# Kernel tuning notes

Hardware: AMD Instinct MI355X
Metric: run time of the kernel (lower is better)

The kernel has to match this reference:

```python
"""Hybrid autoregressive decoder trunk: 4 interleaved layers.

Layer i uses token mixer (i mod 3): 0 = forgetting attention (FoX),
1 = short gated convolution (LFM2-style), 2 = RG-LRU recurrent block (Griffin).
Every layer is a macaron sandwich: half-step SwiGLU FFN -> token mixer -> half-step
SwiGLU FFN. Each sub-layer is pre- and post-RMSNormed (sandwich norm) and modulated
by adaLN shift / scale / gate computed from the per-sequence conditioning vector c.

Inputs:  x (BATCH, SEQ, D_MODEL), c (BATCH, D_MODEL), plus parameters.
Output:  (BATCH, SEQ, D_MODEL).
"""
import jax, jax.numpy as jnp
from jax import lax

D_MODEL = 1024
BATCH = 8
SEQ = 2048
DEPTH = 4

N_MIXERS = 3
N_SUB = 3
FFN_RES_WEIGHT = 0.5
D_FF = 2816
RMS_EPS = 1e-6
FOX_HEADS = 16
FOX_HEAD_DIM = D_MODEL // FOX_HEADS
FOX_BLOCK = 128
SCONV_WIDTH = 3
LRU_WIDTH = D_MODEL
LRU_BLOCKS = 16
LRU_BLOCK_DIM = LRU_WIDTH // LRU_BLOCKS
LRU_CONV_WIDTH = 4
LRU_C = 8.0
N_FOX = len(range(0, DEPTH, N_MIXERS))
N_SCONV = len(range(1, DEPTH, N_MIXERS))
N_LRU = len(range(2, DEPTH, N_MIXERS))


def rmsnorm(x, g):
    x32 = x.astype(jnp.float32)
    y = x32 * lax.rsqrt(jnp.mean(x32 * x32, axis=-1, keepdims=True) + RMS_EPS)
    return y.astype(x.dtype) * g


def causal_depthwise_conv(u, w, b=None):
    k_w, ch = w.shape
    out = lax.conv_general_dilated(
        u, w[:, None, :].astype(u.dtype), window_strides=(1,),
        padding=[(k_w - 1, 0)], dimension_numbers=("NWC", "WIO", "NWC"),
        feature_group_count=ch)
    if b is not None:
        out = out + b
    return out


def swiglu(h, w_in, w_out):
    g, u = jnp.split(h @ w_in, 2, axis=-1)
    return (jax.nn.silu(g) * u) @ w_out


def fox_mixer(h, w_in, b_f, w_out):
    bsz, seq, _ = h.shape
    proj = h @ w_in
    q, k, v, f_logit = jnp.split(proj, [D_MODEL, 2 * D_MODEL, 3 * D_MODEL], axis=-1)
    q = q.reshape(bsz, seq, FOX_HEADS, FOX_HEAD_DIM)
    k = k.reshape(bsz, seq, FOX_HEADS, FOX_HEAD_DIM)
    v = v.reshape(bsz, seq, FOX_HEADS, FOX_HEAD_DIM)
    log_f = jax.nn.log_sigmoid((f_logit + b_f).astype(jnp.float32))
    cum = jnp.cumsum(log_f, axis=1).transpose(0, 2, 1)
    scale = FOX_HEAD_DIM ** -0.5
    outs = []
    for blk in range(seq // FOX_BLOCK):
        s0 = blk * FOX_BLOCK
        s1 = s0 + FOX_BLOCK
        logits = jnp.einsum("bqhd,bkhd->bhqk", q[:, s0:s1], k[:, :s1]).astype(jnp.float32) * scale
        logits = logits + cum[:, :, s0:s1, None] - cum[:, :, None, :s1]
        q_pos = jnp.arange(s0, s1)[:, None]
        k_pos = jnp.arange(s1)[None, :]
        logits = jnp.where(k_pos <= q_pos, logits, -jnp.inf)
        p = jax.nn.softmax(logits, axis=-1).astype(v.dtype)
        outs.append(jnp.einsum("bhqk,bkhd->bqhd", p, v[:, :s1]))
    o = jnp.concatenate(outs, axis=1).reshape(bsz, seq, D_MODEL)
    return o @ w_out


def sconv_mixer(h, w_in, conv_w, w_out):
    b_gate, c_gate, xv = jnp.split(h @ w_in, 3, axis=-1)
    y = b_gate * causal_depthwise_conv(c_gate * xv, conv_w)
    return y @ w_out


def lru_mixer(h, w_in, conv_w, conv_b, w_a, b_a, w_x, b_x, lam, w_out):
    bsz, seq, _ = h.shape
    gate, xb = jnp.split(h @ w_in, 2, axis=-1)
    xb = causal_depthwise_conv(xb, conv_w, conv_b)
    xh = xb.reshape(bsz, seq, LRU_BLOCKS, LRU_BLOCK_DIM)
    r = jax.nn.sigmoid(jnp.einsum("bsni,nij->bsnj", xh, w_a) + b_a).reshape(bsz, seq, LRU_WIDTH)
    i = jax.nn.sigmoid(jnp.einsum("bsni,nij->bsnj", xh, w_x) + b_x).reshape(bsz, seq, LRU_WIDTH)
    log_a = -LRU_C * r.astype(jnp.float32) * jax.nn.softplus(-lam.astype(jnp.float32))
    a = jnp.exp(log_a)
    mult = jnp.sqrt(-jnp.expm1(2.0 * log_a))
    b_term = mult * (i * xb).astype(jnp.float32)

    def combine(left, right):
        a1, b1 = left
        a2, b2 = right
        return a1 * a2, a2 * b1 + b2

    _, hs = lax.associative_scan(combine, (a, b_term), axis=1)
    y = hs.astype(h.dtype) * jax.nn.gelu(gate)
    return y @ w_out


def setup_inputs(seed: int = 0) -> dict:
    key = jax.random.key(seed)
    ks = jax.random.split(key, 24)
    f32 = jnp.float32

    def nrm(k, shape, fan_in):
        return jax.random.normal(k, shape, f32) * (fan_in ** -0.5)

    x = jax.random.normal(ks[0], (BATCH, SEQ, D_MODEL), f32)
    c = jax.random.normal(ks[1], (BATCH, D_MODEL), f32)
    w_cond = nrm(ks[2], (DEPTH, D_MODEL, N_SUB * 3 * D_MODEL), D_MODEL)
    b_cond = 0.02 * jax.random.normal(ks[3], (DEPTH, N_SUB * 3 * D_MODEL), f32)
    norm_pre = 1.0 + 0.05 * jax.random.normal(ks[4], (DEPTH, N_SUB, D_MODEL), f32)
    norm_post = 1.0 + 0.05 * jax.random.normal(ks[5], (DEPTH, N_SUB, D_MODEL), f32)
    w_ffn_in = nrm(ks[6], (DEPTH, 2, D_MODEL, 2 * D_FF), D_MODEL)
    w_ffn_out = nrm(ks[7], (DEPTH, 2, D_FF, D_MODEL), D_FF)
    fox_w_in = nrm(ks[8], (N_FOX, D_MODEL, 3 * D_MODEL + FOX_HEADS), D_MODEL)
    fox_b_f = jax.random.uniform(ks[9], (N_FOX, FOX_HEADS), f32, 1.0, 4.0)
    fox_w_out = nrm(ks[10], (N_FOX, D_MODEL, D_MODEL), D_MODEL)
    sconv_w_in = nrm(ks[11], (N_SCONV, D_MODEL, 3 * D_MODEL), D_MODEL)
    sconv_conv_w = nrm(ks[12], (N_SCONV, SCONV_WIDTH, D_MODEL), SCONV_WIDTH)
    sconv_w_out = nrm(ks[13], (N_SCONV, D_MODEL, D_MODEL), D_MODEL)
    lru_w_in = nrm(ks[14], (N_LRU, D_MODEL, 2 * LRU_WIDTH), D_MODEL)
    lru_conv_w = nrm(ks[15], (N_LRU, LRU_CONV_WIDTH, LRU_WIDTH), LRU_CONV_WIDTH)
    lru_conv_b = 0.02 * jax.random.normal(ks[16], (N_LRU, LRU_WIDTH), f32)
    lru_w_a = nrm(ks[17], (N_LRU, LRU_BLOCKS, LRU_BLOCK_DIM, LRU_BLOCK_DIM), LRU_BLOCK_DIM)
    lru_b_a = 0.02 * jax.random.normal(ks[18], (N_LRU, LRU_BLOCKS, LRU_BLOCK_DIM), f32)
    lru_w_x = nrm(ks[19], (N_LRU, LRU_BLOCKS, LRU_BLOCK_DIM, LRU_BLOCK_DIM), LRU_BLOCK_DIM)
    lru_b_x = 0.02 * jax.random.normal(ks[20], (N_LRU, LRU_BLOCKS, LRU_BLOCK_DIM), f32)
    a_c = jax.random.uniform(ks[21], (N_LRU, LRU_WIDTH), f32, 0.9, 0.999)
    s = a_c ** (1.0 / LRU_C)
    lru_lambda = jnp.log(s) - jnp.log1p(-s)
    lru_w_out = nrm(ks[22], (N_LRU, LRU_WIDTH, D_MODEL), LRU_WIDTH)
    return {
        "x": x, "c": c, "w_cond": w_cond, "b_cond": b_cond,
        "norm_pre": norm_pre, "norm_post": norm_post,
        "w_ffn_in": w_ffn_in, "w_ffn_out": w_ffn_out,
        "fox_w_in": fox_w_in, "fox_b_f": fox_b_f, "fox_w_out": fox_w_out,
        "sconv_w_in": sconv_w_in, "sconv_conv_w": sconv_conv_w, "sconv_w_out": sconv_w_out,
        "lru_w_in": lru_w_in, "lru_conv_w": lru_conv_w, "lru_conv_b": lru_conv_b,
        "lru_w_a": lru_w_a, "lru_b_a": lru_b_a, "lru_w_x": lru_w_x, "lru_b_x": lru_b_x,
        "lru_lambda": lru_lambda, "lru_w_out": lru_w_out,
    }


def reference(x, c, w_cond, b_cond, norm_pre, norm_post, w_ffn_in, w_ffn_out,
              fox_w_in, fox_b_f, fox_w_out, sconv_w_in, sconv_conv_w, sconv_w_out,
              lru_w_in, lru_conv_w, lru_conv_b, lru_w_a, lru_b_a, lru_w_x, lru_b_x,
              lru_lambda, lru_w_out):
    bsz = x.shape[0]
    c_act = jax.nn.silu(c)
    for i in range(DEPTH):
        mod = (c_act @ w_cond[i] + b_cond[i]).reshape(bsz, N_SUB, 3, D_MODEL)
        shift = mod[:, :, 0, None, :]
        scale = mod[:, :, 1, None, :]
        gate = mod[:, :, 2, None, :]

        def pre(h, s):
            return rmsnorm(h, norm_pre[i, s]) * (1.0 + scale[:, s]) + shift[:, s]

        y = swiglu(pre(x, 0), w_ffn_in[i, 0], w_ffn_out[i, 0])
        x = x + FFN_RES_WEIGHT * gate[:, 0] * rmsnorm(y, norm_post[i, 0])

        h = pre(x, 1)
        kind = i % N_MIXERS
        j = i // N_MIXERS
        if kind == 0:
            y = fox_mixer(h, fox_w_in[j], fox_b_f[j], fox_w_out[j])
        elif kind == 1:
            y = sconv_mixer(h, sconv_w_in[j], sconv_conv_w[j], sconv_w_out[j])
        else:
            y = lru_mixer(h, lru_w_in[j], lru_conv_w[j], lru_conv_b[j], lru_w_a[j], lru_b_a[j],
                          lru_w_x[j], lru_b_x[j], lru_lambda[j], lru_w_out[j])
        x = x + gate[:, 1] * rmsnorm(y, norm_post[i, 1])

        y = swiglu(pre(x, 2), w_ffn_in[i, 1], w_ffn_out[i, 1])
        x = x + FFN_RES_WEIGHT * gate[:, 2] * rmsnorm(y, norm_post[i, 2])
    return x
```

## Files before the change

### kernel.hip

```cpp
#include <hip/hip_runtime.h>
#include <hip/hip_cooperative_groups.h>
#include <cstdio>
#include <cstdint>
namespace cg = cooperative_groups;

#define LAS __attribute__((address_space(3)))
typedef unsigned short bf16_t;
typedef short bf16x8 __attribute__((ext_vector_type(8)));
typedef short s16x4 __attribute__((ext_vector_type(4)));
typedef float f32x4 __attribute__((ext_vector_type(4)));
typedef float f32x16 __attribute__((ext_vector_type(16)));
typedef unsigned u32x4 __attribute__((ext_vector_type(4)));
typedef unsigned u32x2 __attribute__((ext_vector_type(2)));

constexpr int D = 1024, NB = 8, SEQ = 2048, M = NB * SEQ, FF = 2816, NLAYER = 4, MODW = 9216;
constexpr int NWAVES = 8, NTHR = 512;
constexpr int LDS_BYTES = 147456;
constexpr int NPH = 42;
constexpr float RMS_EPS = 1e-6f;
constexpr float L2E = 1.4426950408889634f;

constexpr size_t MiB = 1u << 20;
constexpr size_t WS_MOD = 0;
constexpr size_t WS_FL = 2 * MiB;
constexpr size_t WS_WFI = 4 * MiB;
constexpr size_t WS_WFO = 92 * MiB;
constexpr size_t WS_FOXI = 136 * MiB;
constexpr size_t WS_FOXO = 149 * MiB;
constexpr size_t WS_SCI = 153 * MiB;
constexpr size_t WS_SCO = 159 * MiB;
constexpr size_t WS_LRI = 161 * MiB;
constexpr size_t WS_LRO = 165 * MiB;
constexpr size_t WS_XN = 168 * MiB;
constexpr size_t WS_U = 200 * MiB;
constexpr size_t WS_Y = 232 * MiB;
constexpr size_t WS_P = 296 * MiB;
constexpr size_t WS_END = 392 * MiB;

struct Params { const float* in[23]; float* out; unsigned char* ws; int ph_lo, ph_hi; };

__device__ __forceinline__ unsigned f2bf(float f) { unsigned u = __builtin_bit_cast(unsigned, f); return (u + 0x7fffu + ((u >> 16) & 1u)) >> 16; }
__device__ __forceinline__ unsigned pk2(float lo, float hi) { return f2bf(lo) | (f2bf(hi) << 16); }
__device__ __forceinline__ float bf2f(unsigned h) { return __uint_as_float(h << 16); }
__device__ __forceinline__ int crow(int r, int hi) { return (r & 3) + 8 * (r >> 2) + 4 * hi; }
__device__ __forceinline__ float wave_sum(float v) {
#pragma unroll
    for (int o = 1; o < 64; o <<= 1) v += __shfl_xor(v, o);
    return v;
}
#define LDS_WAIT() asm volatile("s_waitcnt lgkmcnt(0)" ::: "memory")

__device__ __forceinline__ void transpose_item(const float* W, int ld, int K, bf16_t* WT, int k0, int n0, int dst_row0, LAS float* scr, int lane) {
#pragma unroll 8
    for (int i = 0; i < 32; ++i) { const int kk = 2 * i + (lane >> 5); scr[kk * 33 + (lane & 31)] = W[(size_t)(k0 + kk) * ld + n0 + (lane & 31)]; }
    LDS_WAIT(); asm volatile("" ::: "memory");
    const int c = lane & 7;
#pragma unroll
    for (int j = 0; j < 4; ++j) { const int n = (lane >> 3) + 8 * j; const LAS float* s = scr + (8 * c) * 33 + n;
        u32x4 o; o.x = pk2(s[0 * 33], s[1 * 33]); o.y = pk2(s[2 * 33], s[3 * 33]); o.z = pk2(s[4 * 33], s[5 * 33]); o.w = pk2(s[6 * 33], s[7 * 33]);
        *(u32x4*)(WT + (size_t)(dst_row0 + n) * K + k0 + 8 * c) = o; }
    LDS_WAIT(); asm volatile("" ::: "memory");
}
__device__ __forceinline__ void transpose_matrix_item(const float* W, int ld, int K, int N, bf16_t* WT, int mode, int item, LAS float* scr, int lane) {
    const int nblk = N / 32, kb = item / nblk, nb = item % nblk, n0 = 32 * nb;
    int dr = n0;
    if (mode == 1) { if (n0 < FF) dr = (n0 >> 7) * 256 + (n0 & 127); else { const int j = n0 - FF; dr = (j >> 7) * 256 + 128 + (j & 127); } }
    transpose_item(W, ld, K, WT, 64 * kb, n0, dr, scr, lane);
}

__device__ __forceinline__ void prologue_phase(const Params& p, LAS unsigned char* lds, int tid, int lane, int wave) {
    unsigned char* ws = p.ws;
    LAS float* cact = (LAS float*)lds;
    LAS float* part = (LAS float*)(lds + 32768);
    for (int i = tid; i < NB * D; i += NTHR) { const float v = p.in[1][i]; cact[i] = v / (1.f + __expf(-v)); }
    __syncthreads();
    float* MOD = (float*)(ws + WS_MOD);
    for (int task = blockIdx.x; task < NLAYER * MODW / 64; task += gridDim.x) {
        const int gc = task * 64, li = gc / MODW, n0 = gc % MODW;
        const float* W = p.in[2] + (size_t)li * D * MODW + n0 + lane;
        float acc[NB];
#pragma unroll
        for (int b = 0; b < NB; ++b) acc[b] = 0.f;
        const int kbeg = wave * 128;
#pragma unroll 8
        for (int k = 0; k < 128; ++k) { const float w = W[(size_t)(kbeg + k) * MODW];
#pragma unroll
            for (int b = 0; b < NB; ++b) acc[b] += w * cact[b * D + kbeg + k]; }
#pragma unroll
        for (int b = 0; b < NB; ++b) part[(wave * NB + b) * 64 + lane] = acc[b];
        __syncthreads();
        { const int b = tid >> 6; float s = 0.f;
#pragma unroll
          for (int w = 0; w < NWAVES; ++w) s += part[(w * NB + b) * 64 + lane];
          MOD[(size_t)(li * NB + b) * MODW + n0 + lane] = s + p.in[3][li * MODW + n0 + lane]; }
        __syncthreads();
    }
    LAS float* scr = (LAS float*)(lds + 49152 + wave * 8448);
    const int gw = blockIdx.x * NWAVES + wave, NGW = gridDim.x * NWAVES;
    constexpr int I_FI = 16 * 176, I_FO = 44 * 32, I_FXI = 16 * 96, I_SQ = 16 * 32, I_LRI = 16 * 64;
    constexpr int E0 = 8 * I_FI, E1 = E0 + 8 * I_FO, E2 = E1 + 2 * I_FXI, E3 = E2 + 2 * I_SQ, E4 = E3 + I_FXI, E5 = E4 + I_SQ, E6 = E5 + I_LRI, E7 = E6 + I_SQ;
    for (int it = gw; it < E7; it += NGW) {
        if (it < E0) { const int m = it / I_FI, r = it % I_FI; transpose_matrix_item(p.in[6] + (size_t)m * D * 2 * FF, 2 * FF, D, 2 * FF, (bf16_t*)(ws + WS_WFI) + (size_t)m * 2 * FF * D, 1, r, scr, lane); }
        else if (it < E1) { const int q = it - E0, m = q / I_FO, r = q % I_FO; transpose_matrix_item(p.in[7] + (size_t)m * FF * D, D, FF, D, (bf16_t*)(ws + WS_WFO) + (size_t)m * D * FF, 0, r, scr, lane); }
        else if (it < E2) { const int q = it - E1, m = q / I_FXI, r = q % I_FXI; transpose_matrix_item(p.in[8] + (size_t)m * D * 3088, 3088, D, 3072, (bf16_t*)(ws + WS_FOXI) + (size_t)m * 3328 * D, 0, r, scr, lane); }
        else if (it < E3) { const int q = it - E2, m = q / I_SQ, r = q % I_SQ; transpose_matrix_item(p.in[10] + (size_t)m * D * D, D, D, D, (bf16_t*)(ws + WS_FOXO) + (size_t)m * D * D, 0, r, scr, lane); }
        else if (it < E4) { transpose_matrix_item(p.in[11], 3072, D, 3072, (bf16_t*)(ws + WS_SCI), 0, it - E3, scr, lane); }
        else if (it < E5) { transpose_matrix_item(p.in[13], D, D, D, (bf16_t*)(ws + WS_SCO), 0, it - E4, scr, lane); }
        else if (it < E6) { transpose_matrix_item(p.in[14], 2048, D, 2048, (bf16_t*)(ws + WS_LRI), 0, it - E5, scr, lane); }
        else { transpose_matrix_item(p.in[22], D, D, D, (bf16_t*)(ws + WS_LRO), 0, it - E6, scr, lane); }
    }
    const int gt = blockIdx.x * NTHR + tid, NGT = gridDim.x * NTHR;
    for (int e = gt; e < 2 * 256 * 128; e += NGT) {
        const int m = e / (256 * 128), r = (e / 128) % 256, kc = e % 128;
        u32x4 o = (u32x4){0u, 0u, 0u, 0u};
        if (r < 16) { const float* W = p.in[8] + (size_t)m * D * 3088 + 3072 + r; const int k = kc * 8;
            o.x = pk2(W[(size_t)(k + 0) * 3088], W[(size_t)(k + 1) * 3088]); o.y = pk2(W[(size_t)(k + 2) * 3088], W[(size_t)(k + 3) * 3088]);
            o.z = pk2(W[(size_t)(k + 4) * 3088], W[(size_t)(k + 5) * 3088]); o.w = pk2(W[(size_t)(k + 6) * 3088], W[(size_t)(k + 7) * 3088]); }
        *(u32x4*)((bf16_t*)(ws + WS_FOXI) + (size_t)m * 3328 * D + (size_t)(3072 + r) * D + kc * 8) = o;
    }
}

__device__ __forceinline__ void thin_phase(const Params& p, int ip, int sp, int in_, int sn, const float* xin, int lane, int wave) {
    const float* MOD = (const float*)(p.ws + WS_MOD);
    const float* Y = (const float*)(p.ws + WS_Y);
    bf16_t* XN = (bf16_t*)(p.ws + WS_XN);
    const int gw = blockIdx.x * NWAVES + wave, NGW = gridDim.x * NWAVES;
    for (int m = gw; m < M; m += NGW) {
        const int b = m >> 11;
        f32x4 x[4];
#pragma unroll
        for (int j = 0; j < 4; ++j) x[j] = *(const f32x4*)(xin + (size_t)m * D + 4 * lane + 256 * j);
        if (ip >= 0) {
            f32x4 y[4]; float ss = 0.f;
#pragma unroll
            for (int j = 0; j < 4; ++j) { y[j] = *(const f32x4*)(Y + (size_t)m * D + 4 * lane + 256 * j); ss += (y[j].x * y[j].x + y[j].y * y[j].y) + (y[j].z * y[j].z + y[j].w * y[j].w); }
            const float rstd = rsqrtf(wave_sum(ss) * (1.f / D) + RMS_EPS) * (sp == 1 ? 1.0f : 0.5f);
            const float* gate = MOD + (size_t)(ip * NB + b) * MODW + sp * 3072 + 2048;
            const float* npost = p.in[5] + (ip * 3 + sp) * D;
#pragma unroll
            for (int j = 0; j < 4; ++j) { const f32x4 g = *(const f32x4*)(gate + 4 * lane + 256 * j), n = *(const f32x4*)(npost + 4 * lane + 256 * j); x[j] = x[j] + g * (y[j] * rstd) * n; }
        }
        if (ip >= 0 || xin != p.out) {
#pragma unroll
            for (int j = 0; j < 4; ++j) *(f32x4*)(p.out + (size_t)m * D + 4 * lane + 256 * j) = x[j];
        }
        if (in_ >= 0) {
            float ss = 0.f;
#pragma unroll
            for (int j = 0; j < 4; ++j) ss += (x[j].x * x[j].x + x[j].y * x[j].y) + (x[j].z * x[j].z + x[j].w * x[j].w);
            const float rstd = rsqrtf(wave_sum(ss) * (1.f / D) + RMS_EPS);
            const float* shift = MOD + (size_t)(in_ * NB + b) * MODW + sn * 3072;
            const float* scale = shift + 1024;
            const float* npre = p.in[4] + (in_ * 3 + sn) * D;
#pragma unroll
            for (int j = 0; j < 4; ++j) { const f32x4 sh = *(const f32x4*)(shift + 4 * lane + 256 * j), sc = *(const f32x4*)(scale + 4 * lane + 256 * j), n = *(const f32x4*)(npre + 4 * lane + 256 * j);
                const f32x4 v = (x[j] * rstd) * n * (sc + 1.0f) + sh;
                u32x2 o; o.x = pk2(v.x, v.y); o.y = pk2(v.z, v.w);
                *(u32x2*)(XN + (size_t)m * D + 4 * lane + 256 * j) = o; }
        }
    }
}

namespace pg8 {
#define PG8_LAS __attribute__((address_space(3)))
typedef unsigned short bf16_t;
typedef short bf16x8 __attribute__((ext_vector_type(8)));
typedef float f32x4 __attribute__((ext_vector_type(4)));
typedef unsigned u32x4 __attribute__((ext_vector_type(4)));
constexpr int BM = 256, BK = 64, HALF = 128, HTB = HALF * BK * 2  , STAGE_BYTES = 8 * HTB, NXCD = 8, WGM = 8;

__host__ __device__ __forceinline__ int lds_byte(int r, int c) { const int st = (r >> 4) * 2 + (c >> 5), rr = r & 15, cc = c & 31, ob = rr * 64 + cc * 2; return st * 1024 + (ob ^ (((ob >> 9) & 1) << 5)); }
__host__ __device__ __forceinline__ void stage_rc(int b, int& R, int& C) { const int st = b / 1024, sb = b % 1024, swz = sb ^ (((sb >> 9) & 1) << 5); R = (st >> 1) * 16 + swz / 64; C = (st & 1) * 32 + (swz % 64) / 2; }
__host__ __device__ __forceinline__ int perm32(int rho) { const int n = rho >> 4, i = rho & 15; return 8 * (i >> 2) + 4 * n + (i & 3); }

struct Unit { int pm, pn; };
struct Gemm { const bf16_t* A; const bf16_t* Bt; int M, N, K; };
// ... 277 lines not shown
                    for (int g = 0; g < 4; ++g) { const f32x4 c0 = *(const LAS f32x4*)(cum + 64 * t + 8 * g + 4 * hi), c1 = *(const LAS f32x4*)(cum + 64 * t + 32 + 8 * g + 4 * hi);
#pragma unroll
                        for (int e = 0; e < 4; ++e) { s0[4 * g + e] = fmaf(s0[4 * g + e], C2, cq - c0[e]); s1[4 * g + e] = fmaf(s1[4 * g + e], C2, cq - c1[e]); } }
                    if (64 * t + 63 > qw0) {
#pragma unroll
                        for (int r = 0; r < 16; ++r) { const int kv = 64 * t + crow(r, hi); if (kv > myq) s0[r] = -INFINITY; if (kv + 32 > myq) s1[r] = -INFINITY; }
                    }
                    const float rm = rowmax32(s0, s1), mnew = fmaxf(mrun, rm), alpha = __builtin_amdgcn_exp2f(mrun - mnew);
                    mrun = mnew;
                    float sacc = 0.f;
#pragma unroll
                    for (int r = 0; r < 16; ++r) { s0[r] = __builtin_amdgcn_exp2f(s0[r] - mnew); s1[r] = __builtin_amdgcn_exp2f(s1[r] - mnew); sacc += s0[r] + s1[r]; }
                    lrun = lrun * alpha + sacc;
                    if (hi == 0) wsf[r32] = alpha;
                    LDS_WAIT();
#pragma unroll
                    for (int r = 0; r < 16; ++r) { const float f = wsf[crow(r, hi)]; o[0][r] *= f; o[1][r] *= f; }
                    u32x4 pw0, pw1, pw2, pw3;
                    pw0 = (u32x4){cvtpk(s0[0], s0[1]), cvtpk(s0[2], s0[3]), cvtpk(s0[4], s0[5]), cvtpk(s0[6], s0[7])};
                    pw1 = (u32x4){cvtpk(s0[8], s0[9]), cvtpk(s0[10], s0[11]), cvtpk(s0[12], s0[13]), cvtpk(s0[14], s0[15])};
                    pw2 = (u32x4){cvtpk(s1[0], s1[1]), cvtpk(s1[2], s1[3]), cvtpk(s1[4], s1[5]), cvtpk(s1[6], s1[7])};
                    pw3 = (u32x4){cvtpk(s1[8], s1[9]), cvtpk(s1[10], s1[11]), cvtpk(s1[12], s1[13]), cvtpk(s1[14], s1[15])};
                    const int vb = (int)(unsigned)(uintptr_t)(lds + AT_V) + ((lane >> 4) & 1) * 32 + (lane & 3) * 8 + (4 * hi + ((lane & 15) >> 2)) * 64;
                    pv_mma(o, vb, __builtin_bit_cast(bf16x8, pw0), __builtin_bit_cast(bf16x8, pw1), __builtin_bit_cast(bf16x8, pw2), __builtin_bit_cast(bf16x8, pw3));
                }
            }
            lrun += __shfl_xor(lrun, 32);
            LDS_WAIT();
            if (hi == 0) wsf[32 + r32] = lrun;
            LDS_WAIT();
            LAS bf16_t* stg = (LAS bf16_t*)(lds + AT_OST) + wave * 2048;
#pragma unroll
            for (int r = 0; r < 16; ++r) { const int orow = crow(r, hi); const float rl = 1.0f / wsf[32 + orow];
                stg[orow * 64 + r32] = (bf16_t)f2bf(o[0][r] * rl); stg[orow * 64 + 32 + r32] = (bf16_t)f2bf(o[1][r] * rl); }
            LDS_WAIT();
#pragma unroll
            for (int i = 0; i < 4; ++i) { const int row = i * 8 + (lane >> 3), ch = lane & 7; const u32x4 vv = *(const LAS u32x4*)(stg + row * 64 + ch * 8);
                *(u32x4*)(U + (rowbase + qw0 + row) * D + h * 64 + ch * 8) = vv; }
            LDS_WAIT();
        }
    }
}

__device__ __forceinline__ void sconv_phase(const Params& p, int tid) {
    const bf16_t* P = (const bf16_t*)(p.ws + WS_P);
    bf16_t* U = (bf16_t*)(p.ws + WS_U);
    const float* cw = p.in[12];
    for (int id = blockIdx.x * NTHR + tid; id < NB * 128 * 128; id += gridDim.x * NTHR) {
        const int c8 = id & 127, tch = (id >> 7) & 127, b = id >> 14, ch0 = c8 * 8, t0 = tch * 16;
        float w0[8], w1[8], w2[8], pm2[8], pm1[8];
#pragma unroll
        for (int e = 0; e < 8; ++e) { w0[e] = cw[ch0 + e]; w1[e] = cw[D + ch0 + e]; w2[e] = cw[2 * D + ch0 + e]; pm2[e] = 0.f; pm1[e] = 0.f; }
#pragma unroll
        for (int tt = -2; tt < 16; ++tt) {
            const int t = t0 + tt;
            float pr[8];
            if (t >= 0) { const bf16_t* row = P + ((size_t)b * SEQ + t) * 3072 + ch0;
                const u32x4 cg_ = *(const u32x4*)(row + 1024), xv = *(const u32x4*)(row + 2048);
#pragma unroll
                for (int e = 0; e < 4; ++e) { pr[2 * e] = bf2f(cg_[e] & 0xffffu) * bf2f(xv[e] & 0xffffu); pr[2 * e + 1] = bf2f(cg_[e] >> 16) * bf2f(xv[e] >> 16); }
            } else {
#pragma unroll
                for (int e = 0; e < 8; ++e) pr[e] = 0.f; }
            if (tt >= 0) { const bf16_t* row = P + ((size_t)b * SEQ + t) * 3072 + ch0; const u32x4 bg = *(const u32x4*)row; float ov[8];
#pragma unroll
                for (int e = 0; e < 4; ++e) { ov[2 * e] = bf2f(bg[e] & 0xffffu) * (w0[2 * e] * pm2[2 * e] + w1[2 * e] * pm1[2 * e] + w2[2 * e] * pr[2 * e]);
                    ov[2 * e + 1] = bf2f(bg[e] >> 16) * (w0[2 * e + 1] * pm2[2 * e + 1] + w1[2 * e + 1] * pm1[2 * e + 1] + w2[2 * e + 1] * pr[2 * e + 1]); }
                u32x4 o; o.x = pk2(ov[0], ov[1]); o.y = pk2(ov[2], ov[3]); o.z = pk2(ov[4], ov[5]); o.w = pk2(ov[6], ov[7]);
                *(u32x4*)(U + ((size_t)b * SEQ + t) * D + ch0) = o; }
#pragma unroll
            for (int e = 0; e < 8; ++e) { pm2[e] = pm1[e]; pm1[e] = pr[e]; }
        }
    }
}

constexpr int LR_XC = 0, LR_A = 36864, LR_B = 69632, LR_AGG = 102400, LR_CARRY = 106496, LR_CW = 106752;
__device__ __forceinline__ float gelu_tanh(float g) { const float u2 = 1.5957691216057308f * (g + 0.044715f * g * g * g); return g / (1.f + __expf(-u2)); }
__device__ __forceinline__ float neg_expm1(float x) {
    const float em = x * (1.f + x * (0.5f + x * (0.16666667f + x * (0.041666668f + x * 0.008333334f))));
    return (x < -0.25f) ? (1.f - __expf(x)) : -em; }
__device__ __forceinline__ float sigmoidf_(float z) { return 1.f / (1.f + __expf(-z)); }
__device__ __forceinline__ void lru_phase(const Params& p, LAS unsigned char* lds, int tid, int lane, int wave) {
    const bf16_t* P = (const bf16_t*)(p.ws + WS_P);
    bf16_t* U = (bf16_t*)(p.ws + WS_U);
    const int r32 = lane & 31, hi = lane >> 5;
    LAS float* LA = (LAS float*)(lds + LR_A); LAS float* LB = (LAS float*)(lds + LR_B);
    LAS float* AGG = (LAS float*)(lds + LR_AGG); LAS float* CARRY = (LAS float*)(lds + LR_CARRY); LAS float* CW = (LAS float*)(lds + LR_CW);
    for (int v = blockIdx.x; v < 256; v += gridDim.x) {
        const int b = v >> 5, n = (v >> 1) & 15, j = v & 1;
        const size_t rowbase = (size_t)b * SEQ;
        __syncthreads();
        if (tid < 256) CW[tid] = p.in[15][(tid >> 6) * D + 64 * n + (tid & 63)];
        else if (tid < 320) CW[tid] = p.in[16][64 * n + (tid - 256)];
        if (tid < 64) CARRY[tid] = 0.f;
        bf16x8 wfa[4], wfx[4];
        { const float* wa = p.in[17] + (size_t)n * 4096 + 32 * j + r32; const float* wx = p.in[19] + (size_t)n * 4096 + 32 * j + r32;
#pragma unroll
          for (int ks = 0; ks < 4; ++ks) { u32x4 ta, tx;
#pragma unroll
              for (int e = 0; e < 4; ++e) { const int k = 16 * ks + 8 * hi + 2 * e;
                  ta[e] = pk2(wa[(size_t)k * 64], wa[(size_t)(k + 1) * 64]); tx[e] = pk2(wx[(size_t)k * 64], wx[(size_t)(k + 1) * 64]); }
              wfa[ks] = __builtin_bit_cast(bf16x8, ta); wfx[ks] = __builtin_bit_cast(bf16x8, tx); } }
        const int chg = 64 * n + 32 * j + r32;
        const float ba = p.in[18][chg], bx = p.in[20][chg];
        float sp; { const float z = -p.in[21][chg]; sp = fmaxf(z, 0.f) + log1pf(__expf(-fabsf(z))); }
        __syncthreads();
        for (int sb = 0; sb < 8; ++sb) {
            const int t0 = sb * 256;
            { const int tl = tid >> 1, kh = tid & 1;
#pragma unroll 1
              for (int c8 = 0; c8 < 4; ++c8) { const int kc = 32 * kh + 8 * c8; float acc[8];
#pragma unroll
                  for (int e = 0; e < 8; ++e) acc[e] = CW[256 + kc + e];
#pragma unroll
                  for (int jj = 0; jj < 4; ++jj) { const int t = t0 + tl - 3 + jj;
                      if (t >= 0) { const u32x4 xv = *(const u32x4*)(P + (rowbase + t) * 2048 + 1024 + 64 * n + kc);
#pragma unroll
                          for (int e = 0; e < 4; ++e) { acc[2 * e] += CW[jj * 64 + kc + 2 * e] * bf2f(xv[e] & 0xffffu); acc[2 * e + 1] += CW[jj * 64 + kc + 2 * e + 1] * bf2f(xv[e] >> 16); } } }
                  u32x4 o; o.x = pk2(acc[0], acc[1]); o.y = pk2(acc[2], acc[3]); o.z = pk2(acc[4], acc[5]); o.w = pk2(acc[6], acc[7]);
                  *(LAS u32x4*)(lds + LR_XC + tl * 144 + kc * 2) = o; } }
            __syncthreads();
            { f32x16 ra, rx;
#pragma unroll
              for (int r = 0; r < 16; ++r) { ra[r] = 0.f; rx[r] = 0.f; }
#pragma unroll
              for (int ks = 0; ks < 4; ++ks) { const bf16x8 af = *(const LAS bf16x8*)(lds + LR_XC + (32 * wave + r32) * 144 + (16 * ks + 8 * hi) * 2);
                  ra = __builtin_amdgcn_mfma_f32_32x32x16_bf16(af, wfa[ks], ra, 0, 0, 0);
                  rx = __builtin_amdgcn_mfma_f32_32x32x16_bf16(af, wfx[ks], rx, 0, 0, 0); }
#pragma unroll
              for (int r = 0; r < 16; ++r) { const int tl = 32 * wave + crow(r, hi);
                  const float xc = bf2f(*(const LAS bf16_t*)(lds + LR_XC + tl * 144 + (32 * j + r32) * 2));
                  const float rg = sigmoidf_(ra[r] + ba), ig = sigmoidf_(rx[r] + bx);
                  const float la = -8.0f * rg * sp, a = __expf(la), mult = sqrtf(neg_expm1(2.0f * la));
                  LA[tl * 32 + r32] = a; LB[tl * 32 + r32] = mult * ig * xc; } }
            __syncthreads();
            { const int ch = tid & 31, tc = tid >> 5;
              float Aa = 1.f, Bv = 0.f;
#pragma unroll 4
              for (int i = 0; i < 16; ++i) { const float a = LA[(16 * tc + i) * 32 + ch], bb = LB[(16 * tc + i) * 32 + ch]; Bv = a * Bv + bb; Aa *= a; }
              AGG[tc * 64 + ch] = Aa; AGG[tc * 64 + 32 + ch] = Bv;
              __syncthreads();
              float hst = CARRY[(sb & 1) * 32 + ch];
              for (int c = 0; c < tc; ++c) hst = AGG[c * 64 + ch] * hst + AGG[c * 64 + 32 + ch];
#pragma unroll 4
              for (int i = 0; i < 16; ++i) { const int tl = 16 * tc + i; hst = LA[tl * 32 + ch] * hst + LB[tl * 32 + ch];
                  const float g = bf2f(P[(rowbase + t0 + tl) * 2048 + 64 * n + 32 * j + ch]);
                  U[(rowbase + t0 + tl) * D + 64 * n + 32 * j + ch] = (bf16_t)f2bf(hst * gelu_tanh(g)); }
              if (tc == 15) CARRY[((sb + 1) & 1) * 32 + ch] = hst; }
            __syncthreads();
        }
    }
}

__global__ void __launch_bounds__(NTHR, 2) fwd_megakernel(Params p) {
    extern __shared__ __attribute__((aligned(16))) unsigned char lds_raw[];
    LAS unsigned char* lds = (LAS unsigned char*)lds_raw;
    cg::grid_group grid = cg::this_grid();
    const int tid0 = threadIdx.x, wave = __builtin_amdgcn_readfirstlane(tid0 >> 6);
    unsigned char* ws = p.ws;
    bf16_t* XN = (bf16_t*)(ws + WS_XN); bf16_t* Ub = (bf16_t*)(ws + WS_U); bf16_t* Pb = (bf16_t*)(ws + WS_P);
    float* Y = (float*)(ws + WS_Y); float* FL = (float*)(ws + WS_FL);
    for (int ph = p.ph_lo; ph < p.ph_hi; ++ph) {
        int tid = tid0; asm volatile("" : "+v"(tid));
        const int lane = tid & 63;
        if (ph == 0) prologue_phase(p, lds, tid, lane, wave);
        else if (ph == NPH - 1) thin_phase(p, 3, 2, -1, 0, p.out, lane, wave);
        else {
            const int i = (ph - 1) / 10, k = (ph - 1) % 10, kind = i % 3, jm = i / 3;
            if (k == 0) { if (i == 0) thin_phase(p, -1, 0, 0, 0, p.in[0], lane, wave); else thin_phase(p, i - 1, 2, i, 0, p.out, lane, wave); }
            else if (k == 3) thin_phase(p, i, 0, i, 1, p.out, lane, wave);
            else if (k == 7) thin_phase(p, i, 1, i, 2, p.out, lane, wave);
            else if (k == 1 || k == 8) { const int s = (k == 1) ? 0 : 1;
                pg8::Gemm g{XN, (const bf16_t*)(ws + WS_WFI) + (size_t)(i * 2 + s) * 2 * FF * D, M, 2 * FF, D}; pg8::StaticOrder S; S.init(M, 2 * FF, (int)gridDim.x, (int)blockIdx.x);
                pg8::EpiSwiglu E{Pb, FF}; pg8::gemm_phase<pg8::EpiSwiglu, pg8::StaticOrder, true, true>(lds, g, S, E); }
            else if (k == 2 || k == 9) { const int s = (k == 2) ? 0 : 1;
                pg8::Gemm g{Pb, (const bf16_t*)(ws + WS_WFO) + (size_t)(i * 2 + s) * D * FF, M, D, FF}; pg8::StaticOrder S; S.init(M, D, (int)gridDim.x, (int)blockIdx.x);
                pg8::EpiF32 E{Y, D}; pg8::gemm_phase<pg8::EpiF32, pg8::StaticOrder, true, true>(lds, g, S, E); }
            else if (k == 4) {
                const bf16_t* W = (kind == 0) ? (const bf16_t*)(ws + WS_FOXI) + (size_t)jm * 3328 * D : (kind == 1) ? (const bf16_t*)(ws + WS_SCI) : (const bf16_t*)(ws + WS_LRI);
                const int N = (kind == 0) ? 3328 : (kind == 1) ? 3072 : 2048, ldp = (kind == 2) ? 2048 : 3072;
                pg8::Gemm g{XN, W, M, N, D}; pg8::StaticOrder S; S.init(M, N, (int)gridDim.x, (int)blockIdx.x);
                pg8::EpiProj E{Pb, ldp, ldp, FL}; pg8::gemm_phase<pg8::EpiProj, pg8::StaticOrder, true, true>(lds, g, S, E); }
            else if (k == 5) {
                if (kind == 0) attn_phase(p, jm, lds, tid, lane, wave);
                else if (kind == 1) sconv_phase(p, tid);
                else lru_phase(p, lds, tid, lane, wave); }
            else {
                const bf16_t* W = (kind == 0) ? (const bf16_t*)(ws + WS_FOXO) + (size_t)jm * D * D : (kind == 1) ? (const bf16_t*)(ws + WS_SCO) : (const bf16_t*)(ws + WS_LRO);
                pg8::Gemm g{Ub, W, M, D, D}; pg8::StaticOrder S; S.init(M, D, (int)gridDim.x, (int)blockIdx.x);
                pg8::EpiF32 E{Y, D}; pg8::gemm_phase<pg8::EpiF32, pg8::StaticOrder, true, true>(lds, g, S, E); }
        }
        if (ph + 1 < p.ph_hi) grid.sync();
    }
}

extern "C" void kernel_launch(void* const* d_in, const int* in_sizes, int n_in, void* d_out, int out_size, void* d_ws, size_t ws_size, hipStream_t stream) {
    static int grid = 0;
    if (grid == 0) {
        if (n_in != 23 || out_size != M * D || ws_size < WS_END) { fprintf(stderr, "kernel_launch: unexpected problem (n_in %d out %d ws %zu)\n", n_in, out_size, ws_size); grid = -1; return; }
        int dev = 0, cus = 0, per_cu = 0;
        hipGetDevice(&dev); hipDeviceGetAttribute(&cus, hipDeviceAttributeMultiprocessorCount, dev);
        hipFuncSetAttribute((const void*)fwd_megakernel, hipFuncAttributeMaxDynamicSharedMemorySize, LDS_BYTES);
        hipOccupancyMaxActiveBlocksPerMultiprocessor(&per_cu, (const void*)fwd_megakernel, NTHR, LDS_BYTES);
        if (per_cu < 1) per_cu = 1;
        (void)hipGetLastError();
        grid = cus;
        if (grid > 256) grid = 256;
    }
    if (grid < 0) return;
    Params p{};
    for (int i = 0; i < 23; ++i) p.in[i] = (const float*)d_in[i];
    p.out = (float*)d_out; p.ws = (unsigned char*)d_ws; p.ph_lo = 0; p.ph_hi = NPH;
    void* args[] = {&p};
    hipError_t e = hipLaunchCooperativeKernel((const void*)fwd_megakernel, dim3(grid), dim3(NTHR), args, LDS_BYTES, stream);
    if (e != hipSuccess) fprintf(stderr, "cooperative launch failed: %s (grid %d)\n", hipGetErrorString(e), grid);
}
```

Measured before the change: 4.910 ms.

## Replace cooperative grid.sync with hierarchical per-XCD atomic barrier

```diff
diff --git a/kernel.hip b/kernel.hip
--- a/kernel.hip
+++ b/kernel.hip
@@ -17,11 +17,13 @@
 constexpr int NWAVES = 8, NTHR = 512;
 constexpr int LDS_BYTES = 147456;
 constexpr int NPH = 42;
+constexpr int LDS_BARST = LDS_BYTES - 64;
 constexpr float RMS_EPS = 1e-6f;
 constexpr float L2E = 1.4426950408889634f;
 
 constexpr size_t MiB = 1u << 20;
 constexpr size_t WS_MOD = 0;
+constexpr size_t WS_BAR = 1536 * 1024;
 constexpr size_t WS_FL = 2 * MiB;
 constexpr size_t WS_WFI = 4 * MiB;
 constexpr size_t WS_WFO = 92 * MiB;
@@ -605,6 +607,74 @@
     }
 }
 
+#define XB_TMO      128
+#define XB_XCNT(j)  (256  + 64 * (j))
+#define XB_XSUB(j)  (1280 + 64 * (j))
+#define XB_XGEN(j)  (2304 + 64 * (j))
+#define XB_TOP      3328
+#define XB_TOPGEN   3392
+#define XCD_BAR_WORDS 3456
+#define XB_SPIN_CAP (1u << 18)
+
+__device__ __forceinline__ unsigned xb_ld(unsigned* p)              { return __hip_atomic_load(p, __ATOMIC_RELAXED, __HIP_MEMORY_SCOPE_AGENT); }
+__device__ __forceinline__ unsigned xb_add(unsigned* p, unsigned v) { return __hip_atomic_fetch_add(p, v, __ATOMIC_RELAXED, __HIP_MEMORY_SCOPE_AGENT); }
+__device__ __forceinline__ unsigned xb_xcc_id() { return (unsigned)__builtin_amdgcn_s_getreg((3 << 11) | 20) & 0xFu; }
+#define XB_SPIN(cond, bar) do { unsigned _sp = 0; while (cond) { __builtin_amdgcn_s_sleep(1); \
+    if ((++_sp & 255u) == 0u) { if (xb_ld(&(bar)[XB_TMO])) break; if (_sp > XB_SPIN_CAP) { atomicAdd(&(bar)[XB_TMO], 1u); break; } } } } while (0)
+
+struct XcdBarrier {
+    unsigned* bar; unsigned x;
+    volatile LAS unsigned* st;
+};
+
+__device__ __forceinline__ XcdBarrier xcd_barrier_post(unsigned* bar, volatile LAS unsigned* st) {
+    XcdBarrier b; b.bar = bar; b.x = xb_xcc_id(); b.st = st;
+    if (threadIdx.x == 0) (void)xb_add(&bar[XB_XCNT(b.x)], 1u);
+    return b;
+}
+__device__ __forceinline__ void xcd_barrier_complete(unsigned* bar, unsigned x, unsigned& nloc, unsigned& nx) {
+    const unsigned G = gridDim.x * gridDim.y * gridDim.z;
+    unsigned sum, cnt, mine, sp = 0u;
+    for (;;) {
+        sum = 0u; cnt = 0u; mine = 0u;
+#pragma unroll
+        for (unsigned j = 0; j < 16; ++j) { const unsigned c = xb_ld(&bar[XB_XCNT(j)]); sum += c; cnt += (c > 0u) ? 1u : 0u; mine = (j == x) ? c : mine; }
+        if (sum == G) break;
+        __builtin_amdgcn_s_sleep(1);
+        if ((++sp & 255u) == 0u) { if (xb_ld(&bar[XB_TMO])) break; if (sp > XB_SPIN_CAP) { atomicAdd(&bar[XB_TMO], 1u); break; } }
+    }
+    nloc = mine > 0u ? mine : 1u; nx = cnt > 0u ? cnt : 1u;
+}
+
+__device__ __forceinline__ void xcd_barrier(const XcdBarrier& b) {
+    asm volatile("s_waitcnt vmcnt(0)" ::: "memory");
+    __syncthreads();
+    if (threadIdx.x == 0) {
+        unsigned* bar = b.bar;
+        __builtin_amdgcn_s_waitcnt(0);
+        unsigned nloc = b.st[0], nx = b.st[1];
+        if (nloc == 0u) { xcd_barrier_complete(bar, b.x, nloc, nx); b.st[0] = nloc; b.st[1] = nx; }
+        const unsigned old = xb_add(&bar[XB_XSUB(b.x)], 1u);
+        const unsigned gen = old / nloc;
+        if (old + 1u == (gen + 1u) * nloc) {
+            __builtin_amdgcn_fence(__ATOMIC_RELEASE, "agent");
+            asm volatile("s_waitcnt vmcnt(0)" ::: "memory");
+            const unsigned og = xb_add(&bar[XB_TOP], 1u);
+            const unsigned tg = og / nx;
+            if (og + 1u == (tg + 1u) * nx) xb_add(&bar[XB_TOPGEN], 1u);
+            else XB_SPIN(xb_ld(&bar[XB_TOPGEN]) == tg, bar);
+            __builtin_amdgcn_fence(__ATOMIC_ACQUIRE, "agent");
+            xb_add(&bar[XB_XGEN(b.x)], 1u);
+            asm volatile("s_waitcnt vmcnt(0)" ::: "memory");
+        } else {
+            XB_SPIN(xb_ld(&bar[XB_XGEN(b.x)]) == gen, bar);
+            __builtin_amdgcn_fence(__ATOMIC_ACQUIRE, "agent");
+            asm volatile("s_waitcnt vmcnt(0)" ::: "memory");
+        }
+    }
+    __syncthreads();
+}
+
 __global__ void __launch_bounds__(NTHR, 2) fwd_megakernel(Params p) {
     extern __shared__ __attribute__((aligned(16))) unsigned char lds_raw[];
     LAS unsigned char* lds = (LAS unsigned char*)lds_raw;
@@ -613,6 +683,9 @@
     unsigned char* ws = p.ws;
     bf16_t* XN = (bf16_t*)(ws + WS_XN); bf16_t* Ub = (bf16_t*)(ws + WS_U); bf16_t* Pb = (bf16_t*)(ws + WS_P);
     float* Y = (float*)(ws + WS_Y); float* FL = (float*)(ws + WS_FL);
+    if (tid0 < 16) ((LAS unsigned*)(lds + LDS_BARST))[tid0] = 0u;
+    __syncthreads();
+    XcdBarrier bar = xcd_barrier_post((unsigned*)(ws + WS_BAR), (volatile LAS unsigned*)(lds + LDS_BARST));
     for (int ph = p.ph_lo; ph < p.ph_hi; ++ph) {
         int tid = tid0; asm volatile("" : "+v"(tid));
         const int lane = tid & 63;
@@ -643,7 +716,7 @@
                 pg8::Gemm g{Ub, W, M, D, D}; pg8::StaticOrder S; S.init(M, D, (int)gridDim.x, (int)blockIdx.x);
                 pg8::EpiF32 E{Y, D}; pg8::gemm_phase<pg8::EpiF32, pg8::StaticOrder, true, true>(lds, g, S, E); }
         }
-        if (ph + 1 < p.ph_hi) grid.sync();
+        if (ph + 1 < p.ph_hi) { if (ph == 0) grid.sync(); else xcd_barrier(bar); }
     }
 }
 
@@ -664,6 +737,7 @@
     Params p{};
     for (int i = 0; i < 23; ++i) p.in[i] = (const float*)d_in[i];
     p.out = (float*)d_out; p.ws = (unsigned char*)d_ws; p.ph_lo = 0; p.ph_hi = NPH;
+    (void)hipMemsetAsync((unsigned char*)d_ws + WS_BAR, 0, 16384, stream);
     void* args[] = {&p};
     hipError_t e = hipLaunchCooperativeKernel((const void*)fwd_megakernel, dim3(grid), dim3(NTHR), args, LDS_BYTES, stream);
     if (e != hipSuccess) fprintf(stderr, "cooperative launch failed: %s (grid %d)\n", hipGetErrorString(e), grid);
```

New measurement: 4.183 ms. -14.8%, faster.
